# Kernel tuning notes

Measured on AMD Instinct MI355X. Metric: run time of the kernel, lower is better.

The kernel has to match this reference:

```python
"""Hybrid decoder block: parallel head groups (Hymba-style) mixing a causal multi-scale
pooling mixer (PoolFormer-style) with differential attention (Diff-Transformer-style),
sandwich RMSNorm (Gemma-2 style), partial rotary (theta=500000, first quarter of each
q/k head dim) and a dense SwiGLU FFN.

Inputs:
  x          (BATCH, SEQ, D_MODEL) float32 residual stream
  positions  (BATCH, SEQ) int32 token positions (used by rotary)
  per-layer weights stacked on a leading DEPTH axis.
Output:
  (BATCH, SEQ, D_MODEL) float32
"""
import math
import jax, jax.numpy as jnp
from jax import lax

D_MODEL = 2048
BATCH = 2
SEQ = 4096
DEPTH = 1

MIX_WIDTH = D_MODEL
POOL_WIDTH = MIX_WIDTH // 2
ATTN_WIDTH = MIX_WIDTH - POOL_WIDTH
POOL_WINDOWS = (2, 4, 8, 16)
N_POOL_GROUPS = len(POOL_WINDOWS)
POOL_GROUP_DIM = POOL_WIDTH // N_POOL_GROUPS
DIFF_HEAD_DIM = 64
DIFF_V_DIM = 2 * DIFF_HEAD_DIM
N_DIFF_HEADS = ATTN_WIDTH // DIFF_V_DIM
QK_WIDTH = N_DIFF_HEADS * 2 * DIFF_HEAD_DIM
IN_WIDTH = POOL_WIDTH + 2 * QK_WIDTH + ATTN_WIDTH
ROPE_THETA = 500000.0
ROT_DIM = DIFF_HEAD_DIM // 4
D_FF = int(math.ceil(8 * D_MODEL / 3 / 256) * 256)
Q_BLOCK = 128
NORM_EPS = 1e-6
NEG_INF = -1e30


def rms_norm(x, g):
    xf = x.astype(jnp.float32)
    y = xf * lax.rsqrt(jnp.mean(xf * xf, axis=-1, keepdims=True) + NORM_EPS)
    return (y * g.astype(jnp.float32)).astype(x.dtype)


def lambda_init_fn(layer_idx):
    return 0.8 - 0.6 * math.exp(-0.3 * layer_idx)


def apply_partial_rope(t, positions):
    half = ROT_DIM // 2
    inv_freq = ROPE_THETA ** (-jnp.arange(0, ROT_DIM, 2, dtype=jnp.float32) / ROT_DIM)
    ang = positions.astype(jnp.float32)[..., None] * inv_freq
    cos = jnp.cos(ang)[:, :, None, None, :]
    sin = jnp.sin(ang)[:, :, None, None, :]
    tf = t.astype(jnp.float32)
    x1 = tf[..., :half]
    x2 = tf[..., half:ROT_DIM]
    rot = jnp.concatenate([x1 * cos - x2 * sin, x2 * cos + x1 * sin], axis=-1)
    return jnp.concatenate([rot, tf[..., ROT_DIM:]], axis=-1).astype(t.dtype)


def causal_multiscale_pool(u, pool_w, pool_scale):
    B, S, _ = u.shape
    ug = u.reshape(B, S, N_POOL_GROUPS, POOL_GROUP_DIM)
    ugf = ug.astype(jnp.float32)
    cs = jnp.cumsum(ugf, axis=1)
    t = jnp.arange(S)
    means = []
    for g, w in enumerate(POOL_WINDOWS):
        c = cs[:, :, g]
        prev = jnp.pad(c, ((0, 0), (w, 0), (0, 0)))[:, :S]
        cnt = jnp.minimum(t + 1, w).astype(jnp.float32)[None, :, None]
        means.append((c - prev) / cnt)
    mean = jnp.stack(means, axis=2)
    pooled = (mean - ugf).astype(u.dtype)
    mixed = jnp.einsum('bsgc,gcd->bsgd', pooled, pool_w)
    return mixed.reshape(B, S, POOL_WIDTH) * pool_scale


def differential_attention(q, k, v, lam):
    B, S = q.shape[0], q.shape[1]
    n_blocks = S // Q_BLOCK
    scale = DIFF_HEAD_DIM ** -0.5
    k_idx = jnp.arange(S)

    def block(i):
        start = i * Q_BLOCK
        qb = lax.dynamic_slice_in_dim(q, start, Q_BLOCK, axis=1)
        s = jnp.einsum('bqhcd,bkhcd->bhcqk', qb, k).astype(jnp.float32) * scale
        q_idx = start + jnp.arange(Q_BLOCK)
        mask = k_idx[None, :] <= q_idx[:, None]
        s = jnp.where(mask, s, NEG_INF)
        p = jax.nn.softmax(s, axis=-1)
        diff = p[:, :, 0] - lam * p[:, :, 1]
        return jnp.einsum('bhqk,bkhe->bqhe', diff.astype(v.dtype), v)

    out = lax.map(block, jnp.arange(n_blocks))
    out = jnp.transpose(out, (1, 0, 2, 3, 4)).reshape(B, S, N_DIFF_HEADS, DIFF_V_DIM)
    return out


def setup_inputs(seed: int = 0) -> dict:
    key = jax.random.key(seed)
    ks = jax.random.split(key, 20)
    f32 = jnp.float32

    def normal(k, shape, scale):
        return jax.random.normal(k, shape, f32) * scale

    def gain(k, shape):
        return 1.0 + 0.02 * jax.random.normal(k, shape, f32)

    x = jax.random.normal(ks[0], (BATCH, SEQ, D_MODEL), f32)
    positions = jnp.broadcast_to(jnp.arange(SEQ, dtype=jnp.int32)[None, :], (BATCH, SEQ))
    return {
        "x": x,
        "positions": positions,
        "pre_mix_norm": gain(ks[1], (DEPTH, D_MODEL)),
        "post_mix_norm": gain(ks[2], (DEPTH, D_MODEL)),
        "w_in": normal(ks[3], (DEPTH, D_MODEL, IN_WIDTH), D_MODEL ** -0.5),
        "pool_w": normal(ks[4], (DEPTH, N_POOL_GROUPS, POOL_GROUP_DIM, POOL_GROUP_DIM), POOL_GROUP_DIM ** -0.5),
        "pool_scale": gain(ks[5], (DEPTH, POOL_WIDTH)),
        "lam_q1": normal(ks[6], (DEPTH, DIFF_HEAD_DIM), 0.1),
        "lam_k1": normal(ks[7], (DEPTH, DIFF_HEAD_DIM), 0.1),
        "lam_q2": normal(ks[8], (DEPTH, DIFF_HEAD_DIM), 0.1),
        "lam_k2": normal(ks[9], (DEPTH, DIFF_HEAD_DIM), 0.1),
        "subln_w": gain(ks[10], (DEPTH, DIFF_V_DIM)),
        "w_out": normal(ks[11], (DEPTH, MIX_WIDTH, D_MODEL), MIX_WIDTH ** -0.5),
        "pre_ffn_norm": gain(ks[12], (DEPTH, D_MODEL)),
        "post_ffn_norm": gain(ks[13], (DEPTH, D_MODEL)),
        "w_gate": normal(ks[14], (DEPTH, D_MODEL, D_FF), D_MODEL ** -0.5),
        "w_up": normal(ks[15], (DEPTH, D_MODEL, D_FF), D_MODEL ** -0.5),
        "w_down": normal(ks[16], (DEPTH, D_FF, D_MODEL), D_FF ** -0.5),
    }


def reference(x, positions, pre_mix_norm, post_mix_norm, w_in, pool_w, pool_scale,
              lam_q1, lam_k1, lam_q2, lam_k2, subln_w, w_out,
              pre_ffn_norm, post_ffn_norm, w_gate, w_up, w_down):
    B, S, _ = x.shape
    h = x
    for l in range(DEPTH):
        lambda_init = lambda_init_fn(l)
        hn = rms_norm(h, pre_mix_norm[l])
        proj = hn @ w_in[l]
        u_pool = proj[..., :POOL_WIDTH]
        q = proj[..., POOL_WIDTH:POOL_WIDTH + QK_WIDTH].reshape(B, S, N_DIFF_HEADS, 2, DIFF_HEAD_DIM)
        k = proj[..., POOL_WIDTH + QK_WIDTH:POOL_WIDTH + 2 * QK_WIDTH].reshape(B, S, N_DIFF_HEADS, 2, DIFF_HEAD_DIM)
        v = proj[..., POOL_WIDTH + 2 * QK_WIDTH:].reshape(B, S, N_DIFF_HEADS, DIFF_V_DIM)

        pool_out = causal_multiscale_pool(u_pool, pool_w[l], pool_scale[l])

        q = apply_partial_rope(q, positions)
        k = apply_partial_rope(k, positions)
        lam = (jnp.exp(jnp.sum(lam_q1[l].astype(jnp.float32) * lam_k1[l].astype(jnp.float32)))
               - jnp.exp(jnp.sum(lam_q2[l].astype(jnp.float32) * lam_k2[l].astype(jnp.float32)))
               + lambda_init)
        attn = differential_attention(q, k, v, lam)
        attn = rms_norm(attn, subln_w[l]) * (1.0 - lambda_init)
        attn_out = attn.reshape(B, S, ATTN_WIDTH)

        mixed = jnp.concatenate([pool_out, attn_out], axis=-1) @ w_out[l]
        h = h + rms_norm(mixed, post_mix_norm[l])

        hn = rms_norm(h, pre_ffn_norm[l])
        ff = (jax.nn.silu(hn @ w_gate[l]) * (hn @ w_up[l])) @ w_down[l]
        h = h + rms_norm(ff, post_ffn_norm[l])
    return h
```

## Files before the change

### kernel.hip

```cpp
#include <hip/hip_runtime.h>
#include <cstdio>
#include <cstdint>
namespace pg8 {
#define PG8_LAS __attribute__((address_space(3)))
typedef unsigned short bf16_t;
typedef short bf16x8 __attribute__((ext_vector_type(8)));
typedef float f32x4 __attribute__((ext_vector_type(4)));
typedef unsigned u32x4 __attribute__((ext_vector_type(4)));
constexpr int BM = 256, BK = 64, HALF = 128, HTB = HALF * BK * 2  , STAGE_BYTES = 8 * HTB, NXCD = 8, WGM = 8;

__host__ __device__ __forceinline__ int lds_byte(int r, int c) { const int st = (r >> 4) * 2 + (c >> 5), rr = r & 15, cc = c & 31, ob = rr * 64 + cc * 2; return st * 1024 + (ob ^ (((ob >> 9) & 1) << 5)); }
__host__ __device__ __forceinline__ void stage_rc(int b, int& R, int& C) { const int st = b / 1024, sb = b % 1024, swz = sb ^ (((sb >> 9) & 1) << 5); R = (st >> 1) * 16 + swz / 64; C = (st & 1) * 32 + (swz % 64) / 2; }
__host__ __device__ __forceinline__ int perm32(int rho) { const int n = rho >> 4, i = rho & 15; return 8 * (i >> 2) + 4 * n + (i & 3); }

struct Unit { int pm, pn; };
struct Gemm { const bf16_t* A; const bf16_t* Bt; int M, N, K; size_t a_pn_stride; };

struct StaticOrder {
    int nM, nN, nwg, G, c;
    __host__ __device__ void init(int M, int N, int G_, int c_) { nM = M / BM; nN = N / BM; nwg = nM * nN; G = G_; c = c_; }
    __host__ __device__ bool next(int i, Unit& u) const {
        const long L = (long)i * G + c; if (L >= nwg) return false;
        int wgid = (int)L; { const int q = nwg / NXCD, r = nwg % NXCD, xcd = wgid % NXCD, off = wgid / NXCD; wgid = (xcd < r ? xcd * (q + 1) : r * (q + 1) + (xcd - r) * q) + off; }
        const int nig = WGM * nN, gid = wgid / nig, fm = gid * WGM, gsz = (nM - fm) < WGM ? (nM - fm) : WGM;
// ... 272 lines not shown
  kf[0]=*(const __attribute__((address_space(3))) bf16x8*)(kp);      kf[1]=*(const __attribute__((address_space(3))) bf16x8*)(kp+512);
  kf[2]=*(const __attribute__((address_space(3))) bf16x8*)(kp+2048); kf[3]=*(const __attribute__((address_space(3))) bf16x8*)(kp+2560);
  kf[4]=*(const __attribute__((address_space(3))) bf16x8*)(kp+4096); kf[5]=*(const __attribute__((address_space(3))) bf16x8*)(kp+4608);
  kf[6]=*(const __attribute__((address_space(3))) bf16x8*)(kp+6144); kf[7]=*(const __attribute__((address_space(3))) bf16x8*)(kp+6656);
}
__device__ __forceinline__ void kload2(bf16x8*kf,lds_cptr kp,int j){ kf[2*j]=*(const __attribute__((address_space(3))) bf16x8*)(kp+j*2048); kf[2*j+1]=*(const __attribute__((address_space(3))) bf16x8*)(kp+j*2048+512); }
__device__ __forceinline__ s16x4 vtr(lds_cptr p){ return __builtin_bit_cast(s16x4,__builtin_amdgcn_ds_read_tr16_b64_v4i16((__attribute__((address_space(3))) v4i16_t*)p)); }
__device__ __forceinline__ float rowmax(const f32x16&p0,const f32x16&p1){
  float a=max3f(p0[0],p0[1],p1[0]),b=max3f(p0[2],p0[3],p1[1]);a=max3f(a,p1[2],p1[3]);
  #pragma unroll
  for(int r=4;r<16;r+=4){a=max3f(a,p0[r],p0[r+1]);b=max3f(b,p0[r+2],p0[r+3]);a=max3f(a,p1[r],p1[r+1]);b=max3f(b,p1[r+2],p1[r+3]);}
  const float m=max2f(a,b);
  auto rr=__builtin_amdgcn_permlane32_swap(__float_as_uint(m),__float_as_uint(m),false,false);
  return max2f(__uint_as_float(rr[0]),__uint_as_float(rr[1]));
}
__device__ __forceinline__ void pv(f32x16*o,int vb,bf16x8 pa0,bf16x8 pa1,bf16x8 pa2,bf16x8 pa3){
  #pragma unroll
  for(int d0=0;d0<2;++d0){s16x4 lo[4],hi[4];
    #pragma unroll
    for(int ks=0;ks<4;++ks){
      asm volatile("ds_read_b64_tr_b16 %0,%1 offset:%c2":"=&v"(lo[ks]):"v"(vb),"i"(d0*4096+ks*1024):"memory");
      asm volatile("ds_read_b64_tr_b16 %0,%1 offset:%c2":"=&v"(hi[ks]):"v"(vb),"i"(d0*4096+ks*1024+512):"memory");}
    asm volatile("s_waitcnt lgkmcnt(0)":::"memory");SBAR();
    #define PK(k) (bf16x8){lo[k][0],lo[k][1],lo[k][2],lo[k][3],hi[k][0],hi[k][1],hi[k][2],hi[k][3]}
    o[d0]=__builtin_amdgcn_mfma_f32_32x32x16_bf16(pa0,PK(0),o[d0],0,0,0);
    o[d0]=__builtin_amdgcn_mfma_f32_32x32x16_bf16(pa1,PK(1),o[d0],0,0,0);
    o[d0]=__builtin_amdgcn_mfma_f32_32x32x16_bf16(pa2,PK(2),o[d0],0,0,0);
    o[d0]=__builtin_amdgcn_mfma_f32_32x32x16_bf16(pa3,PK(3),o[d0],0,0,0);
    #undef PK
  }
}

#ifndef ATTN_STORE16
#define ATTN_STORE16(p,v) (*(u32x4*)(p)=(v))
#endif
template<int THRL> __device__ __forceinline__ void attn_unit(int b,int h,int vcol,int ocol,int qb,const bf16*Q,const bf16*__restrict__ K,const bf16*__restrict__ V,bf16*O,char*shm){
  int tid_=threadIdx.x; asm volatile("":"+v"(tid_)); const int tid=tid_,lane=tid&63,r32=lane&31,hi=lane>>5; const int wid=__builtin_amdgcn_readfirstlane(tid>>6);
  const long rowbase=(long)b*SEQ; const int q0=qb*QB;
  const bf16*Qw=Q+(rowbase+q0+wid*QBLK)*DM+h*D;
  const bf16*Kh=K+rowbase*DM+h*D,*Vh=V+rowbase*DM+vcol;
  const unsigned lds0=(unsigned)(uintptr_t)shm;
  float*wsf=(float*)(shm+LDS_WS)+wid*64;
  const bf16*ksrc=Kh+(long)lane*DM+wid*8;
  const bf16*vsrc=Vh+(long)(16*(wid&3)+(lane>>2))*DM+(wid>>2)*32+(lane&3)*8;
  const unsigned kdst=lds0+LDS_K+wid*1024, vdst=lds0+LDS_V+wid*1024;
  #define DMA_K(t,slot) glds16(ksrc+(long)(t)*KVBLK*DM,(unsigned)__builtin_amdgcn_readfirstlane(kdst+(slot)))
  #define DMA_V(t,slot) glds16(vsrc+(long)(t)*KVBLK*DM,(unsigned)__builtin_amdgcn_readfirstlane(vdst+(slot)))
  const int vb0=(int)(lds0+LDS_V)+((lane>>4)&1)*32+(lane&3)*8+(4*hi+((lane&15)>>2))*64;
  const char*Kbase=shm+LDS_K; bf16x8 kf[8];
  const lds_cptr shm3=(lds_cptr)shm; const lds_cptr kp0=shm3+LDS_K+hi*1024+r32*16; const lds_cptr vp0=shm3+LDS_V+((lane>>4)&1)*32+(lane&3)*8+(4*hi+((lane&15)>>2))*64;
  const int NT=(q0+QB)/KVBLK;
  DMA_K(0,0);DMA_V(0,0);DMA_K(1,SLOTB);
  bf16x8 qr[4];
  #pragma unroll
  for(int d0=0;d0<4;++d0)qr[d0]=*reinterpret_cast<const bf16x8*>(&Qw[(long)r32*DM+d0*16+hi*8]);
  float mhat=0.f,l_reg=0.f;f32x16 o[2];o[0]=f32x16{};o[1]=f32x16{};f32x16 negm=f32x16{};asm volatile("":"+v"(negm));
  const int qrel=wid*QBLK+r32;
  #define CMASK(P0,P1,t) do{int jb_=(t)-(NT-4); if(jb_>=0)cmask(P0,P1,jb_,qrel,hi);}while(0)
  bool resc=false;
  #define START(P0,P1) do{ const float rm=rowmax(P0,P1); resc=false; \
    { const float dl=rm; mhat=fadd_s(mhat,dl); \
      _Pragma("unroll") for(int r=0;r<16;++r){P0[r]=fsub_s(P0[r],dl);P1[r]=fsub_s(P1[r],dl);} \
      _Pragma("unroll") for(int r=0;r<16;++r)negm[r]=-mhat; asm volatile("":"+v"(negm)); } \
    _Pragma("unroll") for(int r=0;r<16;++r)P0[r]=__builtin_amdgcn_exp2f(P0[r]); }while(0)
  #define RESC() do{ if(resc){ asm volatile("s_waitcnt lgkmcnt(0)":::"memory"); \
      _Pragma("unroll") for(int d_=0;d_<2;++d_) _Pragma("unroll") for(int r=0;r<16;++r)o[d_][r]*=wsf[crow(r,hi)]; } }while(0)
  f32x16 pA0,pA1,pB0,pB1;
  int sl_prev=0,sl_cur=0,sl_next=SLOTB;
  #define ROT() do{sl_prev=sl_cur;sl_cur=sl_next;sl_next=(sl_next==(NSLOT-1)*SLOTB)?0:sl_next+SLOTB;}while(0)
  DMA_K(2,2*SLOTB);
  WAIT_BAR(3);
  qkt(pA0,pA1,Kbase,qr,negm,r32,hi);asm volatile("s_nop 15\n\ts_nop 7":"+v"(pA0),"+v"(pA1));CMASK(pA0,pA1,0);
  START(pA0,pA1);
  _Pragma("unroll") for(int r=0;r<16;++r)pA1[r]=__builtin_amdgcn_exp2f(pA1[r]);
  WAIT_BAR(0);
  DMA_K(3,0);DMA_V(1,SLOTB);
  ROT();
  kload8(kf,kp0+sl_cur);
  WAIT_BAR(2);
  s16x4 vlo[8],vhi[8]; u32x4 pw0,pw1,pw2,pw3;
  #define PKW(P,B) cvtpk_s(P[B],P[B+1])
  #define PAF(k) __builtin_bit_cast(bf16x8,pw##k)
  #define VFR(i) (bf16x8){vlo[i][0],vlo[i][1],vlo[i][2],vlo[i][3],vhi[i][0],vhi[i][1],vhi[i][2],vhi[i][3]}
  #define PIN(x) asm volatile("":"+v"(x))
  #define MX3(a,b,c) __builtin_fmaxf(__builtin_fmaxf((a),(b)),(c))
  #define GAPA(MF,A0,A1,A2,A3,W0,W1,PW) do{ MF; sacc+=A0; sacc+=A1; sacc+=A2; sacc+=A3; PIN(sacc); W0; W1; PIN(PW); SBAR(); }while(0)
  #define EX(v) __builtin_amdgcn_exp2f(v)
  #define GAPB(MF,X,B) do{ MF; X[B]=EX(X[B]); X[B+1]=EX(X[B+1]); X[B+2]=EX(X[B+2]); X[B+3]=EX(X[B+3]); PIN(X); SBAR(); }while(0)
  #define VRD(i) do{ vlo[i]=vtr(vp_+(((i)>>2)*4096+((i)&3)*1024)); vhi[i]=vtr(vp_+(((i)>>2)*4096+((i)&3)*1024+512)); }while(0)
  #define KRD(G,j) do{ if(G){ kload2(kf,kp0+sl_next,j); SBAR(); } }while(0)
  #define STEP(C0,C1,P0,P1,t,GK,GV,GL) do{ SBAR(); \
    const lds_cptr vp_=vp0+sl_prev; \
    VRD(0); SBAR(); float sacc=(P0[0]+P0[1]); \
    GAPA(C0=__builtin_amdgcn_mfma_f32_32x32x16_bf16(kf[0],qr[0],negm,0,0,0), P0[2],P0[3],P0[4],P0[5],     pw0[0]=PKW(P0,0), pw0[1]=PKW(P0,2), pw0); \
    VRD(4); SBAR(); GAPA(C1=__builtin_amdgcn_mfma_f32_32x32x16_bf16(kf[1],qr[0],negm,0,0,0), P0[6],P0[7],P0[8],P0[9],     pw0[2]=PKW(P0,4), pw0[3]=PKW(P0,6), pw0); \
    VRD(1); SBAR(); GAPA(C0=__builtin_amdgcn_mfma_f32_32x32x16_bf16(kf[2],qr[1],C0,0,0,0),   P0[10],P0[11],P0[12],P0[13], pw1[0]=PKW(P0,8), pw1[1]=PKW(P0,10), pw1); \
    VRD(5); SBAR(); GAPA(C1=__builtin_amdgcn_mfma_f32_32x32x16_bf16(kf[3],qr[1],C1,0,0,0),   P0[14],P0[15],P1[0],P1[1],   pw1[2]=PKW(P0,12),pw1[3]=PKW(P0,14), pw1); \
    VRD(2); SBAR(); GAPA(C0=__builtin_amdgcn_mfma_f32_32x32x16_bf16(kf[4],qr[2],C0,0,0,0),   P1[2],P1[3],P1[4],P1[5],     pw2[0]=PKW(P1,0), pw2[1]=PKW(P1,2), pw2); \
    VRD(6); SBAR(); GAPA(C1=__builtin_amdgcn_mfma_f32_32x32x16_bf16(kf[5],qr[2],C1,0,0,0),   P1[6],P1[7],P1[8],P1[9],     pw2[2]=PKW(P1,4), pw2[3]=PKW(P1,6), pw2); \
    VRD(3); SBAR(); GAPA(C0=__builtin_amdgcn_mfma_f32_32x32x16_bf16(kf[6],qr[3],C0,0,0,0),   P1[10],P1[11],P1[12],P1[13], pw3[0]=PKW(P1,8), pw3[1]=PKW(P1,10), pw3); \
    VRD(7); SBAR(); GAPA(C1=__builtin_amdgcn_mfma_f32_32x32x16_bf16(kf[7],qr[3],C1,0,0,0),   P1[14],P1[15],0.f,0.f,       pw3[2]=PKW(P1,12),pw3[3]=PKW(P1,14), pw3); \
    l_reg+=sacc; \
    if(GK){DMA_K((t)+3,sl_cur);} if(GV){DMA_V((t)+1,sl_next);} \
    CMASK(C0,C1,t); \
    { float a=MX3(C0[0],C0[1],C1[0]),b=MX3(C0[2],C0[3],C1[1]); a=MX3(a,C1[2],C1[3]); \
      _Pragma("unroll") for(int r=4;r<16;r+=4){a=MX3(a,C0[r],C0[r+1]);b=MX3(b,C0[r+2],C0[r+3]);a=MX3(a,C1[r],C1[r+1]);b=MX3(b,C1[r+2],C1[r+3]);} \
      float rm=__builtin_fmaxf(a,b); { auto rr=__builtin_amdgcn_permlane32_swap(__float_as_uint(rm),__float_as_uint(rm),false,false); rm=__builtin_fmaxf(__uint_as_float(rr[0]),__uint_as_float(rr[1])); } \
      resc=false; \
      if(__builtin_expect(__any(rm>(float)THRL),0)){ const float dl=__builtin_fmaxf(rm,0.f); mhat+=dl; \
        _Pragma("unroll") for(int r=0;r<16;++r){C0[r]-=dl;C1[r]-=dl;} \
        _Pragma("unroll") for(int r=0;r<16;++r)negm[r]=-mhat; asm volatile("":"+v"(negm)); \
        const float f=__builtin_amdgcn_exp2f(-dl); l_reg*=f; if(hi==0)wsf[r32]=f; resc=true; } } \
    SBAR(); \
    GAPB(o[0]=__builtin_amdgcn_mfma_f32_32x32x16_bf16(PAF(0),VFR(0),o[0],0,0,0), C0,0); \
    GAPB(o[1]=__builtin_amdgcn_mfma_f32_32x32x16_bf16(PAF(0),VFR(4),o[1],0,0,0), C0,4); \
    KRD(GL,0); GAPB(o[0]=__builtin_amdgcn_mfma_f32_32x32x16_bf16(PAF(1),VFR(1),o[0],0,0,0), C0,8); \
    KRD(GL,1); GAPB(o[1]=__builtin_amdgcn_mfma_f32_32x32x16_bf16(PAF(1),VFR(5),o[1],0,0,0), C0,12); \
    KRD(GL,2); GAPB(o[0]=__builtin_amdgcn_mfma_f32_32x32x16_bf16(PAF(2),VFR(2),o[0],0,0,0), C1,0); \
    KRD(GL,3); GAPB(o[1]=__builtin_amdgcn_mfma_f32_32x32x16_bf16(PAF(2),VFR(6),o[1],0,0,0), C1,4); \
    GAPB(o[0]=__builtin_amdgcn_mfma_f32_32x32x16_bf16(PAF(3),VFR(3),o[0],0,0,0), C1,8); \
    GAPB(o[1]=__builtin_amdgcn_mfma_f32_32x32x16_bf16(PAF(3),VFR(7),o[1],0,0,0), C1,12); \
    }while(0)
  int t=1;
  #undef CMASK
  #define CMASK(P0,P1,t) do{}while(0)
  for(;t+5<NT;t+=2){
    STEP(pB0,pB1,pA0,pA1,t,true,true,true);     WAIT_BAR(2); RESC(); ROT();
    STEP(pA0,pA1,pB0,pB1,t+1,true,true,true);   WAIT_BAR(2); RESC(); ROT();
  }
  #undef CMASK
  #define CMASK(P0,P1,t) do{int jb_=(t)-(NT-4); if(jb_>=0)cmask(P0,P1,jb_,qrel,hi);}while(0)
  #define ENDW(tt) do{ if((tt)+3<NT){WAIT_BAR(2);} else if((tt)+2<NT){WAIT_BAR(1);} else {WAIT_BAR(0);} }while(0)
  for(;t+1<NT;t+=2){
    STEP(pB0,pB1,pA0,pA1,t,(t+3<NT),(t+1<NT),(t+1<NT));       ENDW(t);   RESC(); ROT();
    STEP(pA0,pA1,pB0,pB1,t+1,(t+4<NT),(t+2<NT),(t+2<NT));     ENDW(t+1); RESC(); ROT();
  }
  STEP(pB0,pB1,pA0,pA1,NT-1,false,false,false); RESC();
  { float sacc=pB0[0]+pB0[1]; _Pragma("unroll") for(int r=2;r<16;++r)sacc+=pB0[r]; _Pragma("unroll") for(int r=0;r<16;++r)sacc+=pB1[r]; l_reg+=sacc;
    pw0=(u32x4){PKW(pB0,0),PKW(pB0,2),PKW(pB0,4),PKW(pB0,6)};pw1=(u32x4){PKW(pB0,8),PKW(pB0,10),PKW(pB0,12),PKW(pB0,14)};pw2=(u32x4){PKW(pB1,0),PKW(pB1,2),PKW(pB1,4),PKW(pB1,6)};pw3=(u32x4){PKW(pB1,8),PKW(pB1,10),PKW(pB1,12),PKW(pB1,14)};
    SBAR(); pv(o,vb0+sl_cur,PAF(0),PAF(1),PAF(2),PAF(3)); }
  #undef PKW
  #undef PAF
  #undef VFR
  #undef PIN
  #undef MX3
  #undef GAPA
  #undef GAPB
  #undef EX
  #undef VRD
  #undef KRD
  #undef STEP
  #undef ENDW
  {auto rr=__builtin_amdgcn_permlane32_swap(__float_as_uint(l_reg),__float_as_uint(l_reg),false,false);l_reg=__uint_as_float(rr[0])+__uint_as_float(rr[1]);}
  if(hi==0)wsf[32+r32]=l_reg;asm volatile("s_waitcnt lgkmcnt(0)":::"memory");
  float rli[16];
  #pragma unroll
  for(int r=0;r<16;++r)rli[r]=__builtin_amdgcn_rcpf(wsf[32+crow(r,hi)]);
  bf16*Ow=O+(rowbase+q0+wid*QBLK)*OPITCH+ocol;
  { bf16*stg=(bf16*)(shm+LDS_OST)+wid*2048;
    #pragma unroll
    for(int r=0;r<16;++r){const int orow=crow(r,hi);
      #pragma unroll
      for(int d0=0;d0<2;++d0)stg[orow*64+d0*32+r32]=__float2bfloat16(o[d0][r]*rli[r]);}
    asm volatile("s_waitcnt lgkmcnt(0)":::"memory");
    #pragma unroll
    for(int i=0;i<4;++i){const int row=i*8+(lane>>3),ch=lane&7; const u32x4 v=*(const u32x4*)(stg+row*64+ch*8); ATTN_STORE16(Ow+(long)row*OPITCH+ch*8,v);} }
  asm volatile("s_waitcnt lgkmcnt(0)\n\ts_barrier":::"memory");
  #undef DMA_K
  #undef DMA_V
  #undef CMASK
  #undef START
  #undef RESC
  #undef ROT
}
constexpr int ATTN_LDS_BYTES=LDS_BYTES;
struct AttnTensors { const bf16* Q; const bf16* K; const bf16* V; bf16* O; };
struct AttnUnit { int bh; int qb; };
struct StaticOrder {
  int vcu;
  __device__ __forceinline__ explicit StaticOrder(int grid,int block):vcu((block%8)*(grid/8)+block/8){}
  __device__ __forceinline__ bool next(int i,AttnUnit&u)const{ if(i>=4||vcu>=256)return false; const int s=vcu&3; u.bh=vcu>>2; u.qb=(i==0)?15-s:(i==1)?8+s:(i==2)?7-s:s; return true; }
  __device__ __forceinline__ void a_ready(const AttnUnit&)const{}
  __device__ __forceinline__ void done(const AttnUnit&)const{}
};
template<class Sched,int THRL=8> __device__ __forceinline__ void attn_phase(char*lds,const AttnTensors&T,const Sched&S){
  AttnUnit u;
  for(int i=0;S.next(i,u);++i){ S.a_ready(u); const int vh=u.bh&1,hc=(u.bh>>1)&15,b=u.bh>>5; attn_unit<THRL>(b,hc,(hc>>1)*128+vh*64,(hc*2+vh)*64,u.qb,T.Q,T.K,T.V,T.O,lds); S.done(u); }
}
#undef SBAR
#undef WAIT_BAR
}
#include <hip/hip_cooperative_groups.h>
namespace cg = cooperative_groups;
constexpr int NWAVES = 8;
constexpr int BATCH = 2, SEQ = 4096, D = 2048, M = BATCH * SEQ;
constexpr int PW = 1024, NIN = 4096, FF = 5632, NGU = 2 * FF, NHD = 8;
constexpr float EPS = 1e-6f, LAMBDA_INIT = 0.2f;
constexpr size_t MiB = 1u << 20;
constexpr size_t WS_ROPE = 1 * MiB;
constexpr size_t WS_WIN = 2 * MiB, WS_WPOOL = 18 * MiB, WS_WOUT = 20 * MiB, WS_WGU = 28 * MiB, WS_WD = 72 * MiB;
constexpr size_t WS_XN = 94 * MiB;
constexpr size_t WS_U = 126 * MiB, WS_Q = 142 * MiB, WS_K = 158 * MiB, WS_V = 174 * MiB;
constexpr size_t WS_POOLED = 190 * MiB;
constexpr size_t WS_OSC = 206 * MiB;
constexpr size_t WS_H = 126 * MiB;
constexpr size_t WS_Y1 = 126 * MiB;
constexpr size_t WS_Y2 = 2 * MiB;
constexpr size_t WS_END = 238 * MiB;
static_assert(WS_H + (size_t)M * FF * 2 <= WS_END && WS_Y2 + (size_t)M * D * 2 <= WS_WD && WS_OSC + (size_t)M * 2048 * 2 <= WS_END, "d_ws map");
constexpr int RING_OFF = 0, RING_BYTES = 131072;
constexpr int LDS_BYTES = 147456;
#define GAS __attribute__((address_space(1)))
#define LAS __attribute__((address_space(3)))
typedef unsigned short bf16;
typedef unsigned v4u __attribute__((ext_vector_type(4)));
typedef float f32x4 __attribute__((ext_vector_type(4)));
#define LDS_WAIT() asm volatile("s_waitcnt lgkmcnt(0)" ::: "memory")
__device__ __forceinline__ unsigned f2bf(float f) { unsigned u = __builtin_bit_cast(unsigned, f); return (u + 0x7fffu + ((u >> 16) & 1u)) >> 16; }
__device__ __forceinline__ unsigned pk2(float lo, float hi) { return f2bf(lo) | (f2bf(hi) << 16); }
__device__ __forceinline__ float bflo(unsigned w) { return __builtin_bit_cast(float, w << 16); }
__device__ __forceinline__ float bfhi(unsigned w) { return __builtin_bit_cast(float, w & 0xffff0000u); }
typedef GAS unsigned gu32;
#define RLX_AGENT __ATOMIC_RELAXED, __HIP_MEMORY_SCOPE_AGENT
constexpr size_t WS_CTL = 0, CTL_ZERO_BYTES = 65536;
constexpr int CW_BAR = 4096;
constexpr int LDSCTL_OFF = RING_BYTES, MISC_OFF = LDSCTL_OFF + 320;
#define XB_TMO      128
#define XB_XCNT(j)  (256  + 64 * (j))
#define XB_XSUB(j)  (1280 + 64 * (j))
#define XB_XGEN(j)  (2304 + 64 * (j))
#define XB_TOP      3328
#define XB_TOPGEN   3392
#define XCD_BAR_WORDS 3456
#define XB_SPIN_CAP (1u << 18)

__device__ __forceinline__ unsigned xb_ld(unsigned* p)              { return __hip_atomic_load(p, __ATOMIC_RELAXED, __HIP_MEMORY_SCOPE_AGENT); }
__device__ __forceinline__ unsigned xb_add(unsigned* p, unsigned v) { return __hip_atomic_fetch_add(p, v, __ATOMIC_RELAXED, __HIP_MEMORY_SCOPE_AGENT); }
__device__ __forceinline__ unsigned xb_xcc_id() { return (unsigned)__builtin_amdgcn_s_getreg((3 << 11) | 20) & 0xFu; }
#define XB_SPIN(cond, bar) do { unsigned _sp = 0; while (cond) { __builtin_amdgcn_s_sleep(1); \
    if ((++_sp & 255u) == 0u) { if (xb_ld(&(bar)[XB_TMO])) break; if (_sp > XB_SPIN_CAP) { atomicAdd(&(bar)[XB_TMO], 1u); break; } } } } while (0)

struct XcdBarrier {
    unsigned* bar; unsigned x;
    volatile LAS unsigned* st;
};

__device__ __forceinline__ XcdBarrier xcd_barrier_post(unsigned* bar, volatile LAS unsigned* st) {
    XcdBarrier b; b.bar = bar; b.x = xb_xcc_id(); b.st = st;
    if (threadIdx.x == 0) (void)xb_add(&bar[XB_XCNT(b.x)], 1u);
    return b;
}
__device__ __forceinline__ void xcd_barrier_complete(unsigned* bar, unsigned x, unsigned& nloc, unsigned& nx) {
    const unsigned G = gridDim.x * gridDim.y * gridDim.z;
    unsigned sum, cnt, mine, sp = 0u;
    for (;;) {
        sum = 0u; cnt = 0u; mine = 0u;
#pragma unroll
        for (unsigned j = 0; j < 16; ++j) { const unsigned c = xb_ld(&bar[XB_XCNT(j)]); sum += c; cnt += (c > 0u) ? 1u : 0u; mine = (j == x) ? c : mine; }
        if (sum == G) break;
        __builtin_amdgcn_s_sleep(1);
        if ((++sp & 255u) == 0u) { if (xb_ld(&bar[XB_TMO])) break; if (sp > XB_SPIN_CAP) { atomicAdd(&bar[XB_TMO], 1u); break; } }
    }
    nloc = mine > 0u ? mine : 1u; nx = cnt > 0u ? cnt : 1u;
}

__device__ __forceinline__ void xcd_barrier(const XcdBarrier& b) {
    asm volatile("s_waitcnt vmcnt(0)" ::: "memory");
    __syncthreads();
    if (threadIdx.x == 0) {
        unsigned* bar = b.bar;
        __builtin_amdgcn_s_waitcnt(0);
        unsigned nloc = b.st[0], nx = b.st[1];
        if (nloc == 0u) { xcd_barrier_complete(bar, b.x, nloc, nx); b.st[0] = nloc; b.st[1] = nx; }
        const unsigned old = xb_add(&bar[XB_XSUB(b.x)], 1u);
        const unsigned gen = old / nloc;
        if (old + 1u == (gen + 1u) * nloc) {
            __builtin_amdgcn_fence(__ATOMIC_RELEASE, "agent");
            asm volatile("s_waitcnt vmcnt(0)" ::: "memory");
            const unsigned og = xb_add(&bar[XB_TOP], 1u);
            const unsigned tg = og / nx;
            if (og + 1u == (tg + 1u) * nx) xb_add(&bar[XB_TOPGEN], 1u);
            else XB_SPIN(xb_ld(&bar[XB_TOPGEN]) == tg, bar);
            __builtin_amdgcn_fence(__ATOMIC_ACQUIRE, "agent");
            xb_add(&bar[XB_XGEN(b.x)], 1u);
            asm volatile("s_waitcnt vmcnt(0)" ::: "memory");
        } else {
            XB_SPIN(xb_ld(&bar[XB_XGEN(b.x)]) == gen, bar);
            __builtin_amdgcn_fence(__ATOMIC_ACQUIRE, "agent");
            asm volatile("s_waitcnt vmcnt(0)" ::: "memory");
        }
    }
    __syncthreads();
}

__device__ __forceinline__ float wave_sum(float v) {
#pragma unroll
    for (int o = 1; o < 64; o <<= 1) v += __shfl_xor(v, o);
    return v;
}
__device__ __forceinline__ float dot4(f32x4 a) { return (a.x * a.x + a.y * a.y) + (a.z * a.z + a.w * a.w); }
__device__ __forceinline__ void p0_transpose_item(const float* W, int K, int N, bf16* WT, int row_off, int gu, LAS float* scr, int item, int lane) {
    const int nblk = N / 32, kb = item / nblk, nb = item % nblk, k0 = 64 * kb, n0 = 32 * nb;
    const int drow0 = gu ? ((n0 >> 7) * 256 + (n0 & 127) + row_off) : (row_off + n0);
#pragma unroll 8
    for (int i = 0; i < 32; ++i) { const int kk = 2 * i + (lane >> 5); scr[kk * 33 + (lane & 31)] = W[(size_t)(k0 + kk) * N + n0 + (lane & 31)]; }
    LDS_WAIT(); asm volatile("" ::: "memory");
    const int c = lane & 7;
#pragma unroll
    for (int j = 0; j < 4; ++j) { const int n = (lane >> 3) + 8 * j; const LAS float* sp = scr + (8 * c) * 33 + n;
        v4u o; o.x = pk2(sp[0 * 33], sp[1 * 33]); o.y = pk2(sp[2 * 33], sp[3 * 33]); o.z = pk2(sp[4 * 33], sp[5 * 33]); o.w = pk2(sp[6 * 33], sp[7 * 33]);
        *(GAS v4u*)(WT + (size_t)(drow0 + n) * K + k0 + 8 * c) = o; }
    LDS_WAIT(); asm volatile("" ::: "memory");
}
__device__ __forceinline__ void rms_row_to_bf16(const float* xrow, const float* g, bf16* orow, int lane) {
    const GAS f32x4* xr = (const GAS f32x4*)xrow + lane; const GAS f32x4* gr = (const GAS f32x4*)g + lane;
    f32x4 v[8]; float s = 0.f;
#pragma unroll
    for (int j = 0; j < 8; ++j) { v[j] = xr[64 * j]; s += dot4(v[j]); }
    const float r = 1.f / sqrtf(wave_sum(s) * (1.f / D) + EPS);
    GAS unsigned long long* o8 = (GAS unsigned long long*)orow + lane;
#pragma unroll
    for (int j = 0; j < 8; ++j) { const f32x4 gg = gr[64 * j]; const f32x4 y = (v[j] * r) * gg; o8[64 * j] = (unsigned long long)pk2(y.x, y.y) | ((unsigned long long)pk2(y.z, y.w) << 32); }
}

#ifndef PROBE_REP
#define PROBE_REP -1
#endif
#if PROBE_REP >= 0
#define PHASE_LOOP(k) for (int rep_ = 0; rep_ < REPS(k); ++rep_)
#else
#define PHASE_LOOP(k)
#endif
#define REPS(k) ((PROBE_REP == (k)) ? 2 : 1)
struct Args { const float* in[18]; float* out; unsigned char* ws; };
__global__ void __launch_bounds__(NWAVES * 64, 2) mega_fwd(Args args) {
    extern __shared__ __attribute__((aligned(16))) unsigned char lds[];
    cg::grid_group grid = cg::this_grid();
    LAS unsigned char* const L = (LAS unsigned char*)lds;
#define TID_LANE() int tid_ = threadIdx.x; asm volatile("" : "+v"(tid_)); const int tid = tid_, lane = tid & 63; (void)tid; (void)lane
    const int wave = __builtin_amdgcn_readfirstlane((int)threadIdx.x >> 6);
    const int G = gridDim.x, bx = blockIdx.x, vcu = (G % 8 == 0) ? (bx % 8) * (G / 8) + bx / 8 : bx;
    const int gw = vcu * NWAVES + wave, NGW = G * NWAVES;
    for (int u = threadIdx.x; u < (LDS_BYTES - LDSCTL_OFF) / 4; u += NWAVES * 64) ((LAS unsigned*)(L + LDSCTL_OFF))[u] = 0u;
    __syncthreads();
    typedef const __attribute__((address_space(4))) Args* kargp;
    const kargp ap0 = (kargp)__builtin_amdgcn_kernarg_segment_ptr();
#define KARG(i) ({ kargp p_ = ap0; asm volatile("" : "+s"(p_)); p_->in[i]; })
    unsigned char* ws = ({ kargp p_ = ap0; asm volatile("" : "+s"(p_)); p_->ws; });
    float* out = ({ kargp p_ = ap0; asm volatile("" : "+s"(p_)); p_->out; });
    const XcdBarrier bar = xcd_barrier_post((unsigned*)(ws + WS_CTL) + CW_BAR, (volatile LAS unsigned*)(L + MISC_OFF) + 8);
#define GRID_BAR() xcd_barrier(bar)
    float* ROPE = (float*)(ws + WS_ROPE);
    bf16 *Win_t = (bf16*)(ws + WS_WIN), *Wpool_t = (bf16*)(ws + WS_WPOOL), *Wout_t = (bf16*)(ws + WS_WOUT), *Wgu_t = (bf16*)(ws + WS_WGU), *Wd_t = (bf16*)(ws + WS_WD);
    bf16 *XN = (bf16*)(ws + WS_XN), *UB = (bf16*)(ws + WS_U), *QB = (bf16*)(ws + WS_Q), *KB = (bf16*)(ws + WS_K), *VB = (bf16*)(ws + WS_V);
    bf16 *PL = (bf16*)(ws + WS_POOLED), *OSC = (bf16*)(ws + WS_OSC), *HB = (bf16*)(ws + WS_H);
    bf16 *Y1 = (bf16*)(ws + WS_Y1), *Y2 = (bf16*)(ws + WS_Y2);

    PHASE_LOOP(0) {
    {
        TID_LANE();
        LAS float* scr = (LAS float*)(L + RING_OFF + wave * 16384);
        constexpr int I_IN = (D / 64) * (NIN / 32), I_PL = (256 / 64) * (256 / 32), I_OUT = (D / 64) * (D / 32), I_GU = (D / 64) * (FF / 32), I_DN = (FF / 64) * (D / 32);
        constexpr int NITEMS = I_IN + 4 * I_PL + I_OUT + 2 * I_GU + I_DN;
        for (int it = gw; it < NITEMS; it += NGW) {
            int r = it;
            if (r < I_IN) { p0_transpose_item(KARG(4), D, NIN, Win_t, 0, 0, scr, r, lane); continue; } r -= I_IN;
            if (r < 4 * I_PL) { const int gi = r / I_PL; p0_transpose_item(KARG(5) + (size_t)gi * 65536, 256, 256, Wpool_t, gi * 256, 0, scr, r % I_PL, lane); continue; } r -= 4 * I_PL;
            if (r < I_OUT) { p0_transpose_item(KARG(12), D, D, Wout_t, 0, 0, scr, r, lane); continue; } r -= I_OUT;
            if (r < I_GU) { p0_transpose_item(KARG(15), D, FF, Wgu_t, 0, 1, scr, r, lane); continue; } r -= I_GU;
            if (r < I_GU) { p0_transpose_item(KARG(16), D, FF, Wgu_t, 128, 1, scr, r, lane); continue; } r -= I_GU;
            p0_transpose_item(KARG(17), FF, D, Wd_t, 0, 0, scr, r, lane);
        }
        for (int i = bx * (NWAVES * 64) + tid; i < M * 8; i += G * NWAVES * 64) {
            const int f = i & 7; const float invf = f == 0 ? 1.0f : f == 1 ? 0.1939227432012558f : f == 2 ? 0.03760603070259094f : f == 3 ? 0.007292664609849453f : f == 4 ? 0.0014142135623842478f
                : f == 5 ? 0.00027424818836152554f : f == 6 ? 5.318296098266728e-05f : 1.0313386155758053e-05f;
            const float ang = (float)((const int*)KARG(1))[i >> 3] * invf;
            ROPE[(size_t)(i >> 3) * 16 + f] = cosf(ang); ROPE[(size_t)(i >> 3) * 16 + 8 + f] = sinf(ang);
        }
        for (int m = gw; m < M; m += NGW) rms_row_to_bf16(KARG(0) + (size_t)m * D, KARG(2), XN + (size_t)m * D, lane);
    }
    if (G == 0x7fffff) grid.sync();
    GRID_BAR();
    }

    PHASE_LOOP(1) {
    {
        pg8::Gemm g{XN, Win_t, M, NIN, D, 0}; pg8::StaticOrder S; S.init(M, NIN, G, bx);
        pg8::EpiProj E{UB, (size_t)(WS_Q - WS_U) / 2, ROPE, attn_body::C2};
        pg8::gemm_phase<pg8::EpiProj, pg8::StaticOrder, PG8_ALIGN, PG8_SP2>(L + RING_OFF, g, S, E);
    }
    GRID_BAR();
    }

    PHASE_LOOP(2) {
    {
        TID_LANE();
#define POOL_CASE(GI) { constexpr int W = 2 << (GI); float s0 = 0.f, s1 = 0.f, s2 = 0.f, s3 = 0.f, s4 = 0.f, s5 = 0.f, s6 = 0.f, s7 = 0.f; v4u uj[W]; \
            _Pragma("unroll") for (int j = 0; j < W; ++j) uj[j] = *(up - (size_t)(j <= t ? j : 0) * (PW / 8)); \
            _Pragma("unroll") for (int j = 0; j < W; ++j) { const float wj = (j <= t) ? 1.f : 0.f; \
                s0 += wj * bflo(uj[j].x); s1 += wj * bfhi(uj[j].x); s2 += wj * bflo(uj[j].y); s3 += wj * bfhi(uj[j].y); s4 += wj * bflo(uj[j].z); s5 += wj * bfhi(uj[j].z); s6 += wj * bflo(uj[j].w); s7 += wj * bfhi(uj[j].w); } \
            const float ic = 1.0f / (float)((t + 1 < W) ? t + 1 : W); const v4u u0 = uj[0]; v4u o; \
            o.x = pk2(s0 * ic - bflo(u0.x), s1 * ic - bfhi(u0.x)); o.y = pk2(s2 * ic - bflo(u0.y), s3 * ic - bfhi(u0.y)); o.z = pk2(s4 * ic - bflo(u0.z), s5 * ic - bfhi(u0.z)); o.w = pk2(s6 * ic - bflo(u0.w), s7 * ic - bfhi(u0.w)); \
            *(GAS v4u*)(PL + (size_t)(GI) * M * 256 + (size_t)row * 256 + c8 * 8) = o; }
        for (int it = bx * (NWAVES * 64) + tid; it < M * 128; it += G * NWAVES * 64) {
            const int gi = __builtin_amdgcn_readfirstlane(it / (M * 32)), rem = it - gi * (M * 32), row = rem >> 5, c8 = rem & 31, t = row & (SEQ - 1);
            const GAS v4u* up = (const GAS v4u*)(UB + (size_t)row * PW + gi * 256 + c8 * 8);
            if (gi == 0) POOL_CASE(0) else if (gi == 1) POOL_CASE(1) else if (gi == 2) POOL_CASE(2) else POOL_CASE(3)
        }
#undef POOL_CASE
        asm volatile("s_waitcnt vmcnt(0)" ::: "memory"); __syncthreads();
        static_assert(attn_body::ATTN_LDS_BYTES <= RING_BYTES, "attention body geometry vs frame");
        const attn_body::AttnTensors AT{(const attn_body::bf16*)QB, (const attn_body::bf16*)KB, (const attn_body::bf16*)VB, (attn_body::bf16*)OSC};
        const attn_body::StaticOrder S(G, bx);
        attn_body::attn_phase<attn_body::StaticOrder>((char*)lds + RING_OFF, AT, S);
    }
    GRID_BAR();
    }

    PHASE_LOOP(3) {
    {
        TID_LANE();
        const float sa = wave_sum(KARG(7)[lane] * KARG(8)[lane]), sb = wave_sum(KARG(9)[lane] * KARG(10)[lane]);
        const float lam = expf(sa) - expf(sb) + LAMBDA_INIT;
        const int sub = lane & 15;
        const GAS f32x4* sw = (const GAS f32x4*)(KARG(11) + sub * 8); const f32x4 w0 = sw[0], w1 = sw[1];
        for (int it = gw * 4 + (lane >> 4); it < M * NHD; it += NGW * 4) {
            const int row = it >> 3, h = it & 7;
            const GAS v4u* op = (const GAS v4u*)(OSC + (size_t)row * 2048 + h * 256 + sub * 8);
            const v4u o1 = op[0], o2 = op[16];
            float d[8] = {bflo(o1.x) - lam * bflo(o2.x), bfhi(o1.x) - lam * bfhi(o2.x), bflo(o1.y) - lam * bflo(o2.y), bfhi(o1.y) - lam * bfhi(o2.y),
                          bflo(o1.z) - lam * bflo(o2.z), bfhi(o1.z) - lam * bfhi(o2.z), bflo(o1.w) - lam * bflo(o2.w), bfhi(o1.w) - lam * bfhi(o2.w)};
            float ss = ((d[0] * d[0] + d[1] * d[1]) + (d[2] * d[2] + d[3] * d[3])) + ((d[4] * d[4] + d[5] * d[5]) + (d[6] * d[6] + d[7] * d[7]));
            ss += __shfl_xor(ss, 1); ss += __shfl_xor(ss, 2); ss += __shfl_xor(ss, 4); ss += __shfl_xor(ss, 8);
            const float r = 1.f / sqrtf(ss * (1.f / 128.f) + EPS), k = 1.0f - LAMBDA_INIT;
            v4u o; o.x = pk2(d[0] * r * w0.x * k, d[1] * r * w0.y * k); o.y = pk2(d[2] * r * w0.z * k, d[3] * r * w0.w * k);
            o.z = pk2(d[4] * r * w1.x * k, d[5] * r * w1.y * k); o.w = pk2(d[6] * r * w1.z * k, d[7] * r * w1.w * k);
            *(GAS v4u*)(XN + (size_t)row * D + PW + h * 128 + sub * 8) = o;
        }
        int kp = 256; asm volatile("" : "+s"(kp));
        pg8::Gemm g{PL, Wpool_t, M, PW, kp, (size_t)M * 256 * 2}; pg8::StaticOrder S; S.init(M, PW, G, bx);
        pg8::EpiScaleBf16 E{XN, D, KARG(6)};
        pg8::gemm_phase<pg8::EpiScaleBf16, pg8::StaticOrder, PG8_ALIGN, PG8_SP2>(L + RING_OFF, g, S, E);
    }
    GRID_BAR();
    }

    PHASE_LOOP(4) {
    {
        pg8::Gemm g{XN, Wout_t, M, D, D, 0}; pg8::StaticOrder S; S.init(M, D, G, bx);
        pg8::EpiScaleBf16 E{Y1, D, nullptr};
        pg8::gemm_phase<pg8::EpiScaleBf16, pg8::StaticOrder, PG8_ALIGN, PG8_SP2>(L + RING_OFF, g, S, E);
    }
    GRID_BAR();
    }

    PHASE_LOOP(5) {
    { TID_LANE();
    for (int m = gw; m < M; m += NGW) {
        const GAS v4u* yb = (const GAS v4u*)(Y1 + (size_t)m * D) + lane;
        GAS f32x4* hr = (GAS f32x4*)(out + (size_t)m * D) + 2 * lane; const GAS f32x4* xr = (const GAS f32x4*)(KARG(0) + (size_t)m * D) + 2 * lane;
        const GAS f32x4* g1 = (const GAS f32x4*)KARG(3) + 2 * lane; const GAS f32x4* g2 = (const GAS f32x4*)KARG(13) + 2 * lane;
        f32x4 y[8]; float s = 0.f;
#pragma unroll
        for (int j = 0; j < 4; ++j) { const v4u w = yb[64 * j]; y[2 * j] = (f32x4){bflo(w.x), bfhi(w.x), bflo(w.y), bfhi(w.y)}; y[2 * j + 1] = (f32x4){bflo(w.z), bfhi(w.z), bflo(w.w), bfhi(w.w)}; s += dot4(y[2 * j]) + dot4(y[2 * j + 1]); }
        const float r1 = 1.f / sqrtf(wave_sum(s) * (1.f / D) + EPS); float s2 = 0.f;
#pragma unroll
        for (int j = 0; j < 4; ++j)
#pragma unroll
            for (int e = 0; e < 2; ++e) { const int q = 128 * j + e; y[2 * j + e] = xr[q] + (y[2 * j + e] * r1) * g1[q]; s2 += dot4(y[2 * j + e]); hr[q] = y[2 * j + e]; }
        const float r2 = 1.f / sqrtf(wave_sum(s2) * (1.f / D) + EPS);
        GAS v4u* o8 = (GAS v4u*)(XN + (size_t)m * D) + lane;
#pragma unroll
        for (int j = 0; j < 4; ++j) { const f32x4 z0 = (y[2 * j] * r2) * g2[128 * j], z1 = (y[2 * j + 1] * r2) * g2[128 * j + 1]; v4u o; o.x = pk2(z0.x, z0.y); o.y = pk2(z0.z, z0.w); o.z = pk2(z1.x, z1.y); o.w = pk2(z1.z, z1.w); o8[64 * j] = o; }
    }
    }
    GRID_BAR();
    }

    PHASE_LOOP(6) {
    {
        pg8::Gemm g{XN, Wgu_t, M, NGU, D, 0}; pg8::StaticOrder S; S.init(M, NGU, G, bx);
        pg8::EpiSwiGLU E{HB, FF};
        pg8::gemm_phase<pg8::EpiSwiGLU, pg8::StaticOrder, PG8_ALIGN, PG8_SP2>(L + RING_OFF, g, S, E);
    }
    GRID_BAR();
    }

    PHASE_LOOP(7) {
    {
        pg8::Gemm g{HB, Wd_t, M, D, FF, 0}; pg8::StaticOrder S; S.init(M, D, G, bx);
        pg8::EpiScaleBf16 E{Y2, D, nullptr};
        pg8::gemm_phase<pg8::EpiScaleBf16, pg8::StaticOrder, PG8_ALIGN, PG8_SP2>(L + RING_OFF, g, S, E);
    }
    GRID_BAR();
    }

    { TID_LANE();
    for (int m = gw; m < M; m += NGW) {
        const GAS v4u* yb = (const GAS v4u*)(Y2 + (size_t)m * D) + lane;
        GAS f32x4* hr = (GAS f32x4*)(out + (size_t)m * D) + 2 * lane; const GAS f32x4* g1 = (const GAS f32x4*)KARG(14) + 2 * lane;
        f32x4 y[8]; float s = 0.f;
#pragma unroll
        for (int j = 0; j < 4; ++j) { const v4u w = yb[64 * j]; y[2 * j] = (f32x4){bflo(w.x), bfhi(w.x), bflo(w.y), bfhi(w.y)}; y[2 * j + 1] = (f32x4){bflo(w.z), bfhi(w.z), bflo(w.w), bfhi(w.w)}; s += dot4(y[2 * j]) + dot4(y[2 * j + 1]); }
        const float r1 = 1.f / sqrtf(wave_sum(s) * (1.f / D) + EPS);
#pragma unroll
        for (int j = 0; j < 4; ++j)
#pragma unroll
            for (int e = 0; e < 2; ++e) { const int q = 128 * j + e; hr[q] = hr[q] + (y[2 * j + e] * r1) * g1[q]; }
    }
    }
}

extern "C" void kernel_launch(void* const* d_in, const int* in_sizes, int n_in, void* d_out, int out_size, void* d_ws, size_t ws_size, hipStream_t stream) {
    static int grid = 0;
    if (grid == 0) {
        if (n_in != 18 || in_sizes[0] != M * D || out_size != M * D || ws_size < WS_END) { fprintf(stderr, "kernel_launch: built for 18 inputs, x and out of %d floats, >= %zu bytes of workspace; got n_in %d, in0 %d, out %d, ws %zu; nothing launched\n", M * D, (size_t)WS_END, n_in, n_in > 0 ? in_sizes[0] : -1, out_size, ws_size); grid = -1; return; }
        int dev = 0, cus = 0, per_cu = 0;
        if (hipGetDevice(&dev) != hipSuccess || hipDeviceGetAttribute(&cus, hipDeviceAttributeMultiprocessorCount, dev) != hipSuccess) { fprintf(stderr, "kernel_launch: hipGetDevice / hipDeviceGetAttribute failed; nothing launched\n"); grid = -1; return; }
        if (hipFuncSetAttribute((const void*)mega_fwd, hipFuncAttributeMaxDynamicSharedMemorySize, LDS_BYTES) != hipSuccess) { fprintf(stderr, "kernel_launch: hipFuncSetAttribute failed\n"); grid = -1; return; }
        if (hipOccupancyMaxActiveBlocksPerMultiprocessor(&per_cu, (const void*)mega_fwd, NWAVES * 64, LDS_BYTES) != hipSuccess || per_cu < 1) { fprintf(stderr, "kernel_launch: occupancy query reports %d workgroups per CU\n", per_cu); per_cu = 1; }
        (void)hipGetLastError();
        grid = cus * per_cu;
        if (grid != 256) fprintf(stderr, "kernel_launch: grid %d (cus %d x %d); the attention order is built for 256\n", grid, cus, per_cu);
    }
    if (grid < 0) return;
    if (hipMemsetAsync((char*)d_ws + WS_CTL, 0, CTL_ZERO_BYTES, stream) != hipSuccess) { fprintf(stderr, "kernel_launch: hipMemsetAsync of the control words failed; nothing launched\n"); return; }
    Args a{};
    for (int i = 0; i < 18; ++i) a.in[i] = (const float*)d_in[i];
    a.out = (float*)d_out; a.ws = (unsigned char*)d_ws;
    void* kargs[] = {&a};
    const hipError_t le = hipLaunchCooperativeKernel((const void*)mega_fwd, dim3(grid), dim3(NWAVES * 64), kargs, LDS_BYTES, stream);
    if (le != hipSuccess) fprintf(stderr, "kernel_launch: cooperative launch failed: %s (grid %d x %d threads, %d B LDS)\n", hipGetErrorName(le), grid, NWAVES * 64, LDS_BYTES);
}
```

Measured before the change: 997.5 us.

## Defer down-proj weight transpose into FFN phase and prefetch rows in norm loops

Moves the w_down transpose out of phase 0 and runs it after the gate/up GEMM on the upper half of the workgroups (when the grid is 256), so it overlaps with idle time before the barrier instead of lengthening the first phase. The phase-0 transpose now issues all 32 global loads into registers before writing LDS, to raise memory-level parallelism. The residual/RMSNorm row loops in phase 5 and the final epilogue software-prefetch the next row's inputs into registers while the current row is processed. This adds register pressure and makes the work split depend on the grid size; if the gate/up GEMM is balanced, the deferred transpose could lengthen phase 6.

```diff
diff --git a/kernel.hip b/kernel.hip
--- a/kernel.hip
+++ b/kernel.hip
@@ -598,8 +598,11 @@
 __device__ __forceinline__ void p0_transpose_item(const float* W, int K, int N, bf16* WT, int row_off, int gu, LAS float* scr, int item, int lane) {
     const int nblk = N / 32, kb = item / nblk, nb = item % nblk, k0 = 64 * kb, n0 = 32 * nb;
     const int drow0 = gu ? ((n0 >> 7) * 256 + (n0 & 127) + row_off) : (row_off + n0);
-#pragma unroll 8
-    for (int i = 0; i < 32; ++i) { const int kk = 2 * i + (lane >> 5); scr[kk * 33 + (lane & 31)] = W[(size_t)(k0 + kk) * N + n0 + (lane & 31)]; }
+    float wv[32];
+#pragma unroll
+    for (int i = 0; i < 32; ++i) wv[i] = W[(size_t)(k0 + 2 * i + (lane >> 5)) * N + n0 + (lane & 31)];
+#pragma unroll
+    for (int i = 0; i < 32; ++i) scr[(2 * i + (lane >> 5)) * 33 + (lane & 31)] = wv[i];
     LDS_WAIT(); asm volatile("" ::: "memory");
     const int c = lane & 7;
 #pragma unroll
@@ -657,7 +660,7 @@
         TID_LANE();
         LAS float* scr = (LAS float*)(L + RING_OFF + wave * 16384);
         constexpr int I_IN = (D / 64) * (NIN / 32), I_PL = (256 / 64) * (256 / 32), I_OUT = (D / 64) * (D / 32), I_GU = (D / 64) * (FF / 32), I_DN = (FF / 64) * (D / 32);
-        constexpr int NITEMS = I_IN + 4 * I_PL + I_OUT + 2 * I_GU + I_DN;
+        constexpr int NITEMS = I_IN + 4 * I_PL + I_OUT + 2 * I_GU;
         for (int it = gw; it < NITEMS; it += NGW) {
             int r = it;
             if (r < I_IN) { p0_transpose_item(KARG(4), D, NIN, Win_t, 0, 0, scr, r, lane); continue; } r -= I_IN;
@@ -665,7 +668,7 @@
             if (r < I_OUT) { p0_transpose_item(KARG(12), D, D, Wout_t, 0, 0, scr, r, lane); continue; } r -= I_OUT;
             if (r < I_GU) { p0_transpose_item(KARG(15), D, FF, Wgu_t, 0, 1, scr, r, lane); continue; } r -= I_GU;
             if (r < I_GU) { p0_transpose_item(KARG(16), D, FF, Wgu_t, 128, 1, scr, r, lane); continue; } r -= I_GU;
-            p0_transpose_item(KARG(17), FF, D, Wd_t, 0, 0, scr, r, lane);
+            (void)r;
         }
         for (int i = bx * (NWAVES * 64) + tid; i < M * 8; i += G * NWAVES * 64) {
             const int f = i & 7; const float invf = f == 0 ? 1.0f : f == 1 ? 0.1939227432012558f : f == 2 ? 0.03760603070259094f : f == 3 ? 0.007292664609849453f : f == 4 ? 0.0014142135623842478f
@@ -752,18 +755,23 @@
 
     PHASE_LOOP(5) {
     { TID_LANE();
+    const float* xg = KARG(0); const GAS f32x4* g1 = (const GAS f32x4*)KARG(3) + 2 * lane; const GAS f32x4* g2 = (const GAS f32x4*)KARG(13) + 2 * lane;
+    v4u yn[4]; f32x4 xn[8];
+#pragma unroll
+    for (int j = 0; j < 4; ++j) { yn[j] = ((const GAS v4u*)(Y1 + (size_t)gw * D) + lane)[64 * j]; xn[2 * j] = ((const GAS f32x4*)(xg + (size_t)gw * D) + 2 * lane)[128 * j]; xn[2 * j + 1] = ((const GAS f32x4*)(xg + (size_t)gw * D) + 2 * lane)[128 * j + 1]; }
     for (int m = gw; m < M; m += NGW) {
-        const GAS v4u* yb = (const GAS v4u*)(Y1 + (size_t)m * D) + lane;
-        GAS f32x4* hr = (GAS f32x4*)(out + (size_t)m * D) + 2 * lane; const GAS f32x4* xr = (const GAS f32x4*)(KARG(0) + (size_t)m * D) + 2 * lane;
-        const GAS f32x4* g1 = (const GAS f32x4*)KARG(3) + 2 * lane; const GAS f32x4* g2 = (const GAS f32x4*)KARG(13) + 2 * lane;
-        f32x4 y[8]; float s = 0.f;
-#pragma unroll
-        for (int j = 0; j < 4; ++j) { const v4u w = yb[64 * j]; y[2 * j] = (f32x4){bflo(w.x), bfhi(w.x), bflo(w.y), bfhi(w.y)}; y[2 * j + 1] = (f32x4){bflo(w.z), bfhi(w.z), bflo(w.w), bfhi(w.w)}; s += dot4(y[2 * j]) + dot4(y[2 * j + 1]); }
+        GAS f32x4* hr = (GAS f32x4*)(out + (size_t)m * D) + 2 * lane;
+        f32x4 y[8], xv[8]; float s = 0.f;
+#pragma unroll
+        for (int j = 0; j < 4; ++j) { const v4u w = yn[j]; y[2 * j] = (f32x4){bflo(w.x), bfhi(w.x), bflo(w.y), bfhi(w.y)}; y[2 * j + 1] = (f32x4){bflo(w.z), bfhi(w.z), bflo(w.w), bfhi(w.w)}; s += dot4(y[2 * j]) + dot4(y[2 * j + 1]); xv[2 * j] = xn[2 * j]; xv[2 * j + 1] = xn[2 * j + 1]; }
+        { const int mn = (m + NGW < M) ? m + NGW : m;
+#pragma unroll
+          for (int j = 0; j < 4; ++j) { yn[j] = ((const GAS v4u*)(Y1 + (size_t)mn * D) + lane)[64 * j]; xn[2 * j] = ((const GAS f32x4*)(xg + (size_t)mn * D) + 2 * lane)[128 * j]; xn[2 * j + 1] = ((const GAS f32x4*)(xg + (size_t)mn * D) + 2 * lane)[128 * j + 1]; } }
         const float r1 = 1.f / sqrtf(wave_sum(s) * (1.f / D) + EPS); float s2 = 0.f;
 #pragma unroll
         for (int j = 0; j < 4; ++j)
 #pragma unroll
-            for (int e = 0; e < 2; ++e) { const int q = 128 * j + e; y[2 * j + e] = xr[q] + (y[2 * j + e] * r1) * g1[q]; s2 += dot4(y[2 * j + e]); hr[q] = y[2 * j + e]; }
+            for (int e = 0; e < 2; ++e) { const int q = 128 * j + e; y[2 * j + e] = xv[2 * j + e] + (y[2 * j + e] * r1) * g1[q]; s2 += dot4(y[2 * j + e]); hr[q] = y[2 * j + e]; }
         const float r2 = 1.f / sqrtf(wave_sum(s2) * (1.f / D) + EPS);
         GAS v4u* o8 = (GAS v4u*)(XN + (size_t)m * D) + lane;
 #pragma unroll
@@ -778,6 +786,11 @@
         pg8::Gemm g{XN, Wgu_t, M, NGU, D, 0}; pg8::StaticOrder S; S.init(M, NGU, G, bx);
         pg8::EpiSwiGLU E{HB, FF};
         pg8::gemm_phase<pg8::EpiSwiGLU, pg8::StaticOrder, PG8_ALIGN, PG8_SP2>(L + RING_OFF, g, S, E);
+        if (G == 256 ? bx >= 128 : true) {
+            TID_LANE(); LAS float* scr = (LAS float*)(L + RING_OFF + wave * 16384); constexpr int I_DN = (FF / 64) * (D / 32);
+            const int nw = (G == 256) ? 128 * NWAVES : NGW, w0 = (G == 256) ? (bx - 128) * NWAVES + wave : bx * NWAVES + wave;
+            for (int it = w0; it < I_DN; it += nw) p0_transpose_item(KARG(17), FF, D, Wd_t, 0, 0, scr, it, lane);
+        }
     }
     GRID_BAR();
     }
@@ -792,17 +805,23 @@
     }
 
     { TID_LANE();
+    const GAS f32x4* g1 = (const GAS f32x4*)KARG(14) + 2 * lane;
+    v4u yn[4]; f32x4 hn[8];
+#pragma unroll
+    for (int j = 0; j < 4; ++j) { yn[j] = ((const GAS v4u*)(Y2 + (size_t)gw * D) + lane)[64 * j]; hn[2 * j] = ((const GAS f32x4*)(out + (size_t)gw * D) + 2 * lane)[128 * j]; hn[2 * j + 1] = ((const GAS f32x4*)(out + (size_t)gw * D) + 2 * lane)[128 * j + 1]; }
     for (int m = gw; m < M; m += NGW) {
-        const GAS v4u* yb = (const GAS v4u*)(Y2 + (size_t)m * D) + lane;
-        GAS f32x4* hr = (GAS f32x4*)(out + (size_t)m * D) + 2 * lane; const GAS f32x4* g1 = (const GAS f32x4*)KARG(14) + 2 * lane;
-        f32x4 y[8]; float s = 0.f;
-#pragma unroll
-        for (int j = 0; j < 4; ++j) { const v4u w = yb[64 * j]; y[2 * j] = (f32x4){bflo(w.x), bfhi(w.x), bflo(w.y), bfhi(w.y)}; y[2 * j + 1] = (f32x4){bflo(w.z), bfhi(w.z), bflo(w.w), bfhi(w.w)}; s += dot4(y[2 * j]) + dot4(y[2 * j + 1]); }
+        GAS f32x4* hr = (GAS f32x4*)(out + (size_t)m * D) + 2 * lane;
+        f32x4 y[8], hv[8]; float s = 0.f;
+#pragma unroll
+        for (int j = 0; j < 4; ++j) { const v4u w = yn[j]; y[2 * j] = (f32x4){bflo(w.x), bfhi(w.x), bflo(w.y), bfhi(w.y)}; y[2 * j + 1] = (f32x4){bflo(w.z), bfhi(w.z), bflo(w.w), bfhi(w.w)}; s += dot4(y[2 * j]) + dot4(y[2 * j + 1]); hv[2 * j] = hn[2 * j]; hv[2 * j + 1] = hn[2 * j + 1]; }
+        { const int mn = (m + NGW < M) ? m + NGW : m;
+#pragma unroll
+          for (int j = 0; j < 4; ++j) { yn[j] = ((const GAS v4u*)(Y2 + (size_t)mn * D) + lane)[64 * j]; hn[2 * j] = ((const GAS f32x4*)(out + (size_t)mn * D) + 2 * lane)[128 * j]; hn[2 * j + 1] = ((const GAS f32x4*)(out + (size_t)mn * D) + 2 * lane)[128 * j + 1]; } }
         const float r1 = 1.f / sqrtf(wave_sum(s) * (1.f / D) + EPS);
 #pragma unroll
         for (int j = 0; j < 4; ++j)
 #pragma unroll
-            for (int e = 0; e < 2; ++e) { const int q = 128 * j + e; hr[q] = hr[q] + (y[2 * j + e] * r1) * g1[q]; }
+            for (int e = 0; e < 2; ++e) { const int q = 128 * j + e; hr[q] = hv[2 * j + e] + (y[2 * j + e] * r1) * g1[q]; }
     }
     }
 }
```

New measurement: 982.8 us. About the same (-1.5%).
